# Optimization experiments

Measured on AMD Instinct MI355X. Metric: run time of the kernel, lower is better.

## Reference

```python
"""Hybrid bidirectional encoder layer (Griffin-style gated parallel branches).

Per layer (adaLN conditioning from c on every sub-layer):
  1. macaron half-step SwiGLU FFN (pre-RMSNorm, residual weight 1/2)
  2. token mixing: one combined input projection, columns partitioned into
       [Fourier channel groups | MLA q-latent | MLA kv-latent | MLA rotary key | 2 branch gates]
     branch A: real part of 2-D DFT over (positions, group channels) per channel group, linear map to D_MODEL
     branch B: multi-head latent attention (low-rank q and kv, decoupled shared rotary key), bidirectional,
               swept over 128-query blocks, projected to D_MODEL
     merge: per-channel sigmoid gates (one per branch) from the normalised input, sum, one output projection
  3. macaron half-step SwiGLU FFN
Final RMSNorm.

Inputs: x (BATCH, SEQ, D_MODEL) f32, c (BATCH, D_MODEL) f32, positions (BATCH, SEQ) int32,
per-layer weights stacked on a leading DEPTH axis. Output: (BATCH, SEQ, D_MODEL).
"""
import jax, jax.numpy as jnp
from jax import lax

D_MODEL = 1024
BATCH = 4
SEQ = 8192
DEPTH = 1

FOURIER_GROUPS = 4
FOURIER_WIDTH = D_MODEL // 2
FOURIER_GROUP_DIM = FOURIER_WIDTH // FOURIER_GROUPS
MLA_HEADS = 8
QK_NOPE_DIM = 64
QK_ROPE_DIM = 32
V_HEAD_DIM = (D_MODEL // 2) // MLA_HEADS
Q_LORA_RANK = 384
KV_LORA_RANK = 256
Q_BLOCK = 128
ROPE_THETA = 10000.0
D_FF = 2816
NORM_EPS = 1e-6
N_ADA = 9
W_IN_COLS = FOURIER_WIDTH + Q_LORA_RANK + KV_LORA_RANK + QK_ROPE_DIM + 2 * D_MODEL
SPLIT_1 = FOURIER_WIDTH
SPLIT_2 = SPLIT_1 + Q_LORA_RANK
SPLIT_3 = SPLIT_2 + KV_LORA_RANK
SPLIT_4 = SPLIT_3 + QK_ROPE_DIM


def rms_norm(x, g):
    x32 = x.astype(jnp.float32)
    y = x32 * lax.rsqrt(jnp.mean(x32 * x32, axis=-1, keepdims=True) + NORM_EPS)
    return (y * g.astype(jnp.float32)).astype(x.dtype)


def modulate(h, shift, scale):
    return h * (1 + scale[:, None, :]) + shift[:, None, :]


def swiglu(h, w_gate, w_up, w_down):
    return (jax.nn.silu(h @ w_gate) * (h @ w_up)) @ w_down


def rope_tables(positions):
    half = QK_ROPE_DIM // 2
    inv_freq = 1.0 / (ROPE_THETA ** (jnp.arange(half, dtype=jnp.float32) * 2.0 / QK_ROPE_DIM))
    ang = positions.astype(jnp.float32)[..., None] * inv_freq
    return jnp.cos(ang), jnp.sin(ang)


def apply_rope(x, cos, sin):
    x32 = x.astype(jnp.float32)
    x1, x2 = jnp.split(x32, 2, axis=-1)
    out = jnp.concatenate([x1 * cos - x2 * sin, x2 * cos + x1 * sin], axis=-1)
    return out.astype(x.dtype)


def fourier_mix(u):
    b, s, _ = u.shape
    ug = u.reshape(b, s, FOURIER_GROUPS, FOURIER_GROUP_DIM).astype(jnp.float32)
    f = jnp.fft.fft2(ug, axes=(1, 3), norm="ortho").real
    return f.reshape(b, s, FOURIER_WIDTH).astype(u.dtype)


def mla_attention(q_lat, kv_lat, k_rope, positions, q_norm, w_q_up, kv_norm, w_kv_up):
    b, s, _ = q_lat.shape
    q = (rms_norm(q_lat, q_norm) @ w_q_up).reshape(b, s, MLA_HEADS, QK_NOPE_DIM + QK_ROPE_DIM)
    kv = (rms_norm(kv_lat, kv_norm) @ w_kv_up).reshape(b, s, MLA_HEADS, QK_NOPE_DIM + V_HEAD_DIM)
    q_nope, q_rot = q[..., :QK_NOPE_DIM], q[..., QK_NOPE_DIM:]
    k_nope, v = kv[..., :QK_NOPE_DIM], kv[..., QK_NOPE_DIM:]
    cos, sin = rope_tables(positions)
    q_rot = apply_rope(q_rot, cos[:, :, None, :], sin[:, :, None, :])
    k_rot = apply_rope(k_rope, cos, sin)
    sm_scale = (QK_NOPE_DIM + QK_ROPE_DIM) ** -0.5
    q_nope = q_nope * sm_scale
    q_rot = q_rot * sm_scale
    n_blk = s // Q_BLOCK
    qn_b = q_nope.reshape(b, n_blk, Q_BLOCK, MLA_HEADS, QK_NOPE_DIM).transpose(1, 0, 2, 3, 4)
    qr_b = q_rot.reshape(b, n_blk, Q_BLOCK, MLA_HEADS, QK_ROPE_DIM).transpose(1, 0, 2, 3, 4)

    def attend(blk):
        qn_i, qr_i = blk
        scores = (jnp.einsum('bqhd,bkhd->bhqk', qn_i, k_nope)
                  + jnp.einsum('bqhr,bkr->bhqk', qr_i, k_rot))
        p = jax.nn.softmax(scores.astype(jnp.float32), axis=-1).astype(v.dtype)
        return jnp.einsum('bhqk,bkhd->bqhd', p, v)

    o = lax.map(attend, (qn_b, qr_b))
    return o.transpose(1, 0, 2, 3, 4).reshape(b, s, MLA_HEADS * V_HEAD_DIM)


def setup_inputs(seed: int = 0) -> dict:
    key = jax.random.key(seed)
    ks = jax.random.split(key, 24)
    f32 = jnp.float32

    def w(k, shape, fan_in, gain=1.0):
        return (jax.random.normal(k, shape, f32) * (gain * fan_in ** -0.5)).astype(f32)

    def gain(k, shape):
        return 1.0 + 0.02 * jax.random.normal(k, shape, f32)

    L, D = DEPTH, D_MODEL
    x = jax.random.normal(ks[0], (BATCH, SEQ, D), f32)
    c = jax.random.normal(ks[1], (BATCH, D), f32)
    offs = jax.random.randint(ks[2], (BATCH, 1), 0, 1024, dtype=jnp.int32)
    positions = (offs + jnp.arange(SEQ, dtype=jnp.int32)[None, :]).astype(jnp.int32)
    return {
        "x": x,
        "c": c,
        "positions": positions,
        "ada_w": w(ks[3], (L, D, N_ADA * D), D, 0.2),
        "ada_b": 0.02 * jax.random.normal(ks[4], (L, N_ADA * D), f32),
        "ffn1_norm": gain(ks[5], (L, D)),
        "ffn1_w_gate": w(ks[6], (L, D, D_FF), D),
        "ffn1_w_up": w(ks[7], (L, D, D_FF), D),
        "ffn1_w_down": w(ks[8], (L, D_FF, D), D_FF),
        "mix_norm": gain(ks[9], (L, D)),
        "w_in": w(ks[10], (L, D, W_IN_COLS), D),
        "q_norm": gain(ks[11], (L, Q_LORA_RANK)),
        "w_q_up": w(ks[12], (L, Q_LORA_RANK, MLA_HEADS * (QK_NOPE_DIM + QK_ROPE_DIM)), Q_LORA_RANK),
        "kv_norm": gain(ks[13], (L, KV_LORA_RANK)),
        "w_kv_up": w(ks[14], (L, KV_LORA_RANK, MLA_HEADS * (QK_NOPE_DIM + V_HEAD_DIM)), KV_LORA_RANK),
        "w_fourier_out": w(ks[15], (L, FOURIER_WIDTH, D), FOURIER_WIDTH),
        "w_mla_out": w(ks[16], (L, MLA_HEADS * V_HEAD_DIM, D), MLA_HEADS * V_HEAD_DIM),
        "w_out": w(ks[17], (L, D, D), D),
        "ffn2_norm": gain(ks[18], (L, D)),
        "ffn2_w_gate": w(ks[19], (L, D, D_FF), D),
        "ffn2_w_up": w(ks[20], (L, D, D_FF), D),
        "ffn2_w_down": w(ks[21], (L, D_FF, D), D_FF),
        "final_norm": gain(ks[22], (D,)),
    }


def reference(x, c, positions, ada_w, ada_b, ffn1_norm, ffn1_w_gate, ffn1_w_up, ffn1_w_down,
              mix_norm, w_in, q_norm, w_q_up, kv_norm, w_kv_up, w_fourier_out, w_mla_out, w_out,
              ffn2_norm, ffn2_w_gate, ffn2_w_up, ffn2_w_down, final_norm):
    c_act = jax.nn.silu(c)
    for l in range(DEPTH):
        mod = c_act @ ada_w[l] + ada_b[l]
        (sh1, sc1, g1, sh2, sc2, g2, sh3, sc3, g3) = jnp.split(mod, N_ADA, axis=-1)

        h = modulate(rms_norm(x, ffn1_norm[l]), sh1, sc1)
        x = x + 0.5 * g1[:, None, :] * swiglu(h, ffn1_w_gate[l], ffn1_w_up[l], ffn1_w_down[l])

        h = modulate(rms_norm(x, mix_norm[l]), sh2, sc2)
        z = h @ w_in[l]
        u_f, q_lat, kv_lat, k_rope, gate_logits = jnp.split(
            z, [SPLIT_1, SPLIT_2, SPLIT_3, SPLIT_4], axis=-1)
        y_a = fourier_mix(u_f) @ w_fourier_out[l]
        y_b = mla_attention(q_lat, kv_lat, k_rope, positions, q_norm[l], w_q_up[l],
                            kv_norm[l], w_kv_up[l]) @ w_mla_out[l]
        gate_a, gate_b = jnp.split(jax.nn.sigmoid(gate_logits), 2, axis=-1)
        y = (gate_a * y_a + gate_b * y_b) @ w_out[l]
        x = x + g2[:, None, :] * y

        h = modulate(rms_norm(x, ffn2_norm[l]), sh3, sc3)
        x = x + 0.5 * g3[:, None, :] * swiglu(h, ffn2_w_gate[l], ffn2_w_up[l], ffn2_w_down[l])
    return rms_norm(x, final_norm)
```

## Files before the change

### kernel.hip

```cpp
#include <hip/hip_runtime.h>
#include <cstdio>
#include <cstdint>

#define LAS __attribute__((address_space(3)))
#define GAS __attribute__((address_space(1)))
typedef unsigned short bf16_t;
typedef short bf16x8 __attribute__((ext_vector_type(8)));
typedef short s16x4 __attribute__((ext_vector_type(4)));
typedef float f32x4 __attribute__((ext_vector_type(4)));
typedef float f32x2 __attribute__((ext_vector_type(2)));
typedef float f32x16 __attribute__((ext_vector_type(16)));
typedef unsigned u32x4 __attribute__((ext_vector_type(4)));
typedef unsigned u32x2 __attribute__((ext_vector_type(2)));

#ifndef MK_SINGLE
#define MK_SINGLE 1
#endif

constexpr int BATCH = 4, SEQ = 8192, DM = 1024, MTOK = BATCH * SEQ, DFF = 2816, NADA = 9 * DM;
constexpr int NWIN = 3840;
constexpr int QLR = 384, KVLR = 256, NQ = 768, NKV = 1024, ZLW = 768;
constexpr float NORM_EPS = 1e-6f;
constexpr float SCQ = 0.10206207261596575f * 1.4426950408889634f;

// ... 233 lines not shown
#pragma unroll
          for (int ai = 0; ai < 2; ++ai)
#pragma unroll
            for (int m = 0; m < 4; ++m) { const int row = row0 + ai * HALF + m * 16; const f32x4 a = acc[ai][bj][m][0], b = acc[ai][bj][m][1];
              const f32x4 cs = *(const f32x4*)(rope + (size_t)row * 32 + 4 * fq), sn = *(const f32x4*)(rope + (size_t)row * 32 + 16 + 4 * fq);
              f32x4 oa, ob;
              oa[0] = a[0] * cs[0] - a[1] * sn[0]; oa[1] = a[1] * cs[0] + a[0] * sn[0]; oa[2] = a[2] * cs[1] - a[3] * sn[1]; oa[3] = a[3] * cs[1] + a[2] * sn[1];
              ob[0] = b[0] * cs[2] - b[1] * sn[2]; ob[1] = b[1] * cs[2] + b[0] * sn[2]; ob[2] = b[2] * cs[3] - b[3] * sn[3]; ob[3] = b[3] * cs[3] + b[2] * sn[3];
              *(u32x4*)(KR + (size_t)row * 32 + 8 * fq) = pack8(oa, ob); }
        }
      }
    }
  }
};
struct EpiQ { static constexpr bool PERM = true; bf16_t* Q; const float* rsq; const float* rope;
  __device__ __forceinline__ void operator()(const Acc& acc, const Unit& u, int wr, int wc, int fr, int fq) const {
    const int row0 = u.pm * BM + wr * 64 + fr;
#pragma unroll
    for (int ai = 0; ai < 2; ++ai)
#pragma unroll
      for (int m = 0; m < 4; ++m) { const unsigned row = (unsigned)(row0 + ai * HALF + m * 16); const float rs = rsqrtf(rsq[row] * (1.0f / QLR) + NORM_EPS);
#pragma unroll
        for (int bj = 0; bj < 2; ++bj) { const unsigned c0 = (unsigned)(u.pn * BM + bj * HALF + wc * 32 + 8 * fq), d = c0 % 96u;
          f32x4 a = acc[ai][bj][m][0] * rs, b = acc[ai][bj][m][1] * rs;
          if (d >= 64u) { const unsigned j0 = (d - 64u) >> 1; const f32x4 cs = *(const f32x4*)(rope + (row * 32u + j0)), sn = *(const f32x4*)(rope + (row * 32u + 16u + j0));
            f32x4 oa, ob;
            oa[0] = a[0] * cs[0] - a[1] * sn[0]; oa[1] = a[1] * cs[0] + a[0] * sn[0]; oa[2] = a[2] * cs[1] - a[3] * sn[1]; oa[3] = a[3] * cs[1] + a[2] * sn[1];
            ob[0] = b[0] * cs[2] - b[1] * sn[2]; ob[1] = b[1] * cs[2] + b[0] * sn[2]; ob[2] = b[2] * cs[3] - b[3] * sn[3]; ob[3] = b[3] * cs[3] + b[2] * sn[3];
            a = oa; b = ob; }
          *(u32x4*)(Q + (row * (unsigned)NQ + c0)) = pack8(a, b);
          asm volatile("" ::: "memory"); } }
  }
};
struct EpiKV { static constexpr bool PERM = true; bf16_t* KV; const float* rsq;
  __device__ __forceinline__ void operator()(const Acc& acc, const Unit& u, int wr, int wc, int fr, int fq) const {
    const int row0 = u.pm * BM + wr * 64 + fr;
#pragma unroll
    for (int ai = 0; ai < 2; ++ai)
#pragma unroll
      for (int m = 0; m < 4; ++m) { const int row = row0 + ai * HALF + m * 16; const float rs = rsqrtf(rsq[row] * (1.0f / KVLR) + NORM_EPS);
#pragma unroll
        for (int bj = 0; bj < 2; ++bj) { const int c0 = u.pn * BM + bj * HALF + wc * 32 + 8 * fq;
          *(u32x4*)(KV + (size_t)row * NKV + c0) = pack8(acc[ai][bj][m][0] * rs, acc[ai][bj][m][1] * rs); } }
  }
};
template <bool ADD, int GOFF> struct EpiMerge { static constexpr bool PERM = true; bf16_t* YM; const bf16_t* G;
  __device__ __forceinline__ void operator()(const Acc& acc, const Unit& u, int wr, int wc, int fr, int fq) const {
    const int row0 = u.pm * BM + wr * 64 + fr;
#pragma unroll
    for (int ai = 0; ai < 2; ++ai)
#pragma unroll
      for (int m = 0; m < 4; ++m) { const int row = row0 + ai * HALF + m * 16;
#pragma unroll
        for (int bj = 0; bj < 2; ++bj) { const int c0 = u.pn * BM + bj * HALF + wc * 32 + 8 * fq;
          const u32x4 gw = *(const u32x4*)(G + (size_t)row * 2048 + GOFF + c0);
          f32x4 a = acc[ai][bj][m][0], b = acc[ai][bj][m][1];
#ifndef DBG_NOGATE
          a[0] *= bf_lo(gw.x); a[1] *= bf_hi(gw.x); a[2] *= bf_lo(gw.y); a[3] *= bf_hi(gw.y); b[0] *= bf_lo(gw.z); b[1] *= bf_hi(gw.z); b[2] *= bf_lo(gw.w); b[3] *= bf_hi(gw.w);
#else
          a[0] += 1e-30f * bf_lo(gw.x);
#endif
          bf16_t* p = YM + (size_t)row * DM + c0;
          if (ADD) { const u32x4 t = *(const u32x4*)p;
            a[0] += bf_lo(t.x); a[1] += bf_hi(t.x); a[2] += bf_lo(t.y); a[3] += bf_hi(t.y); b[0] += bf_lo(t.z); b[1] += bf_hi(t.z); b[2] += bf_lo(t.w); b[3] += bf_hi(t.w); }
          *(u32x4*)p = pack8(a, b); } }
  }
};
}

namespace attn {
constexpr int SHM_V = 64 * 64 * 2, SHM_K = 64 * 256, LDS_BYTES = 2 * SHM_V + 2 * SHM_K + 8 * 64 * 4;
constexpr float THRL = 11.5f;
#define KSWZ(row, colB) ((row) * 256 + ((colB) ^ (((row) & 7) << 4)))
__device__ __forceinline__ int crow(int r, int hi) { return (r & 3) + 8 * (r >> 2) + 4 * hi; }
typedef short v4i16_t __attribute__((ext_vector_type(4)));
__device__ __forceinline__ s16x4 vtr(const LAS unsigned char* p) { return __builtin_bit_cast(s16x4, __builtin_amdgcn_ds_read_tr16_b64_v4i16((LAS v4i16_t*)p)); }
__device__ __forceinline__ int swap23(int k) { return (k & ~0xC) | ((k & 4) << 1) | ((k & 8) >> 1); }
__device__ __forceinline__ int v_rd_base(int lane) { return ((lane & 3) << 3) | (((lane >> 2) & 3) << 6) | (((lane >> 4) & 1) << 5) | (((lane >> 5) & 1) << 8); }
template <int NB> __device__ __forceinline__ int t_st(int k, int n) { const int kk = swap23(k); return ((kk >> 3) * NB + (n >> 5)) * 512 + ((kk & 7) * 32 + (n & 31)) * 2; }
template <int NB> __device__ __forceinline__ bf16x8 t_frag(const LAS unsigned char* base, int ks, int nb) {
  const s16x4 l = vtr(base + nb * 512 + ks * (1024 * NB)), h = vtr(base + nb * 512 + ks * (1024 * NB) + 512 * NB);
  return (bf16x8){l[0], l[1], l[2], l[3], h[0], h[1], h[2], h[3]};
}
__device__ __forceinline__ void partialSM(f32x16& p0, f32x16& p1, float& m_reg, float& mn, float& alpha) {
  float pmax = p0[0];
#pragma unroll
  for (int r = 1; r < 16; ++r) pmax = fmaxf(pmax, p0[r]);
#pragma unroll
  for (int r = 0; r < 16; ++r) pmax = fmaxf(pmax, p1[r]);
  { auto rr = __builtin_amdgcn_permlane32_swap(__float_as_uint(pmax), __float_as_uint(pmax), false, false);
    pmax = fmaxf(__uint_as_float(rr[0]), __uint_as_float(rr[1])); }
  if (__builtin_expect(__all(pmax - m_reg <= THRL), 1)) { mn = m_reg; alpha = 1.f; }
  else { mn = fmaxf(m_reg, pmax); alpha = __builtin_amdgcn_exp2f(m_reg - mn); m_reg = mn; }
#pragma unroll
  for (int r = 0; r < 16; ++r) { p0[r] -= mn; p1[r] -= mn; }
#pragma unroll
  for (int r = 0; r < 16; ++r) p0[r] = __builtin_amdgcn_exp2f(p0[r]);
}
__device__ __forceinline__ void finishSM(f32x16& p0, f32x16& p1, float alpha, float& l_reg, bf16x8& pa0, bf16x8& pa1, bf16x8& pa2, bf16x8& pa3) {
#pragma unroll
  for (int r = 0; r < 16; ++r) p1[r] = __builtin_amdgcn_exp2f(p1[r]);
  float ps = 0;
#pragma unroll
  for (int r = 0; r < 16; ++r) ps += p0[r];
#pragma unroll
  for (int r = 0; r < 16; ++r) ps += p1[r];
  { auto rr = __builtin_amdgcn_permlane32_swap(__float_as_uint(ps), __float_as_uint(ps), false, false);
    ps = __uint_as_float(rr[0]) + __uint_as_float(rr[1]); }
  l_reg = l_reg * alpha + ps;
#define PK4(P, BASE, OUT) do { unsigned a0 = cvt_pk_bf16(P[BASE + 0], P[BASE + 1]), a1 = cvt_pk_bf16(P[BASE + 2], P[BASE + 3]);   \
    unsigned b0 = cvt_pk_bf16(P[BASE + 4], P[BASE + 5]), b1 = cvt_pk_bf16(P[BASE + 6], P[BASE + 7]);                              \
    auto r0 = __builtin_amdgcn_permlane32_swap(a0, b0, false, false); auto r1 = __builtin_amdgcn_permlane32_swap(a1, b1, false, false); \
    u32x4 w = {r0[0], r1[0], r0[1], r1[1]}; OUT = __builtin_bit_cast(bf16x8, w); } while (0)
  PK4(p0, 0, pa0); PK4(p0, 8, pa1); PK4(p1, 0, pa2); PK4(p1, 8, pa3);
#undef PK4
}
__device__ __forceinline__ void qkt(f32x16& p0, f32x16& p1, const LAS unsigned char* Ks, const bf16x8* qr, int r32, int hi) {
  p0 = f32x16{}; p1 = f32x16{};
#pragma unroll
  for (int d0 = 0; d0 < 6; ++d0) { const int cb = (d0 * 16 + hi * 8) * 2;
    const bf16x8 b0 = *(const LAS bf16x8*)(Ks + KSWZ(r32, cb));
    const bf16x8 b1 = *(const LAS bf16x8*)(Ks + KSWZ(32 + r32, cb));
    p0 = __builtin_amdgcn_mfma_f32_32x32x16_bf16(b0, qr[d0], p0, 0, 0, 0);
    p1 = __builtin_amdgcn_mfma_f32_32x32x16_bf16(b1, qr[d0], p1, 0, 0, 0); }
}
__device__ __forceinline__ void pv2(f32x16* o, const LAS unsigned char* vb, bf16x8 pa0, bf16x8 pa1, bf16x8 pa2, bf16x8 pa3) {
#pragma unroll
  for (int d0 = 0; d0 < 2; ++d0) {
    const bf16x8 v0 = t_frag<2>(vb, 0, d0), v1 = t_frag<2>(vb, 1, d0), v2 = t_frag<2>(vb, 2, d0), v3 = t_frag<2>(vb, 3, d0);
    o[d0] = __builtin_amdgcn_mfma_f32_32x32x16_bf16(pa0, v0, o[d0], 0, 0, 0);
    o[d0] = __builtin_amdgcn_mfma_f32_32x32x16_bf16(pa1, v1, o[d0], 0, 0, 0);
    o[d0] = __builtin_amdgcn_mfma_f32_32x32x16_bf16(pa2, v2, o[d0], 0, 0, 0);
    o[d0] = __builtin_amdgcn_mfma_f32_32x32x16_bf16(pa3, v3, o[d0], 0, 0, 0);
  }
}
__device__ __forceinline__ unsigned f2bf(float f) { unsigned u = __float_as_uint(f); return (u + 0x7fffu + ((u >> 16) & 1u)) >> 16; }

__device__ __forceinline__ void attn_unit(int b, int h, int qb, const bf16_t* Q, const bf16_t* KV, const bf16_t* KR, bf16_t* O, LAS unsigned char* lds, const int wid) {
  const int lane = fresh_lane(), tid = wid * 64 + lane, r32 = lane & 31, hi = lane >> 5;
  LAS unsigned char* V_lds = lds; LAS unsigned char* K_lds = lds + 2 * SHM_V;
  LAS float* ws = (LAS float*)(lds + 2 * SHM_V + 2 * SHM_K) + wid * 64; LAS float* li_l = ws; LAS float* al_l = ws + 32;
  float m_reg = -1e30f, l_reg = 0; f32x16 o[2] = {}; bf16x8 qr[6];
  const size_t tok0 = (size_t)b * SEQ;
  const bf16_t* Qw = Q + (tok0 + qb * 256 + wid * 32 + r32) * NQ + h * 96 + hi * 8;
#pragma unroll
  for (int d0 = 0; d0 < 6; ++d0) qr[d0] = *(const bf16x8*)(Qw + d0 * 16);
  const int srow = tid >> 3, sch = tid & 7;
  const bf16_t* kp = KV + (tok0 + srow) * NKV + h * 128 + sch * 8; const bf16_t* vp = kp + 64; const bf16_t* rp = KR + (tok0 + srow) * 32 + sch * 4;
  const int kst = KSWZ(srow, sch * 16), vst = t_st<2>(srow, sch * 8), rst = KSWZ(srow, 128 + (sch >> 1) * 16) + (sch & 1) * 8;
  const LAS unsigned char* vb0 = V_lds + v_rd_base(lane);
  bf16x8 ksA, vsA, ksB, vsB; u32x2 rsA, rsB;
#define SLOAD(S, k0) do { ks##S = *(const bf16x8*)(kp + (size_t)(k0) * NKV); vs##S = *(const bf16x8*)(vp + (size_t)(k0) * NKV); rs##S = *(const u32x2*)(rp + (size_t)(k0) * 32); } while (0)
#define SWRITE(bf, S) do { *(LAS bf16x8*)(K_lds + (bf) * SHM_K + kst) = ks##S; *(LAS bf16x8*)(V_lds + (bf) * SHM_V + vst) = vs##S; *(LAS u32x2*)(K_lds + (bf) * SHM_K + rst) = rs##S; } while (0)
#define SWAIT() asm volatile("s_waitcnt vmcnt(3)" ::: "memory")
#define RESC(a) do { if (__any((a) < 1.f)) { if (hi == 0) al_l[r32] = (a); LDS_WAIT(); \
    _Pragma("unroll") for (int d = 0; d < 2; ++d) _Pragma("unroll") for (int r = 0; r < 16; ++r) o[d][r] *= al_l[crow(r, hi)]; } } while (0)
#define SBAR() __builtin_amdgcn_sched_barrier(0)
  f32x16 pA0, pA1, pB0, pB1; float mnA, mnB, alA, alB; bf16x8 pa0, pa1, pa2, pa3; constexpr int NT = SEQ / 64;
  SLOAD(A, 0); VM_WAIT(); SWRITE(0, A); __syncthreads();
  qkt(pA0, pA1, K_lds, qr, r32, hi); partialSM(pA0, pA1, m_reg, mnA, alA);
  SLOAD(B, 64); SLOAD(A, 128);
  SWAIT(); SWRITE(1, B); __syncthreads();
  for (int j = 1; j + 1 < NT; j += 2) {
    SBAR(); qkt(pB0, pB1, K_lds + SHM_K, qr, r32, hi);
    finishSM(pA0, pA1, alA, l_reg, pa0, pa1, pa2, pa3); SBAR();
    SLOAD(B, (j + 2) * 64); SBAR();
    pv2(o, vb0, pa0, pa1, pa2, pa3); partialSM(pB0, pB1, m_reg, mnB, alB);
    __syncthreads(); SWAIT(); SWRITE(0, A);
    RESC(alB); __syncthreads();
    SBAR(); qkt(pA0, pA1, K_lds, qr, r32, hi);
    finishSM(pB0, pB1, alB, l_reg, pa0, pa1, pa2, pa3); SBAR();
    if (j + 3 < NT) SLOAD(A, (j + 3) * 64); SBAR();
    pv2(o, vb0 + SHM_V, pa0, pa1, pa2, pa3); partialSM(pA0, pA1, m_reg, mnA, alA);
    __syncthreads(); SWAIT(); SWRITE(1, B);
    RESC(alA); __syncthreads();
  }
  SBAR(); qkt(pB0, pB1, K_lds + SHM_K, qr, r32, hi);
  finishSM(pA0, pA1, alA, l_reg, pa0, pa1, pa2, pa3); SBAR();
  pv2(o, vb0, pa0, pa1, pa2, pa3); partialSM(pB0, pB1, m_reg, mnB, alB);
  __syncthreads(); RESC(alB);
  finishSM(pB0, pB1, alB, l_reg, pa0, pa1, pa2, pa3); SBAR();
  pv2(o, vb0 + SHM_V, pa0, pa1, pa2, pa3);
  if (hi == 0) li_l[r32] = l_reg; LDS_WAIT();
  float rli[16];
#pragma unroll
  for (int r = 0; r < 16; ++r) rli[r] = __builtin_amdgcn_rcpf(li_l[crow(r, hi)]);
  bf16_t* Ow = O + (tok0 + qb * 256 + wid * 32) * 512 + h * 64;
#pragma unroll
  for (int r = 0; r < 16; ++r) { const int orow = crow(r, hi);
#pragma unroll
    for (int d0 = 0; d0 < 2; ++d0) Ow[(size_t)orow * 512 + d0 * 32 + r32] = (bf16_t)f2bf(o[d0][r] * rli[r]); }
  VM_WAIT(); __syncthreads();
#undef SLOAD
#undef SWRITE
#undef SWAIT
#undef RESC
#undef SBAR
}
}

namespace fft {
using attn::crow; using attn::t_st; using attn::t_frag; using attn::v_rd_base; using attn::f2bf;
__device__ __forceinline__ int am64(int row, int k) { return row * 128 + ((((k >> 3) ^ (row & 7))) << 4) + (k & 7) * 2; }
__device__ __forceinline__ int am128(int row, int k) { return row * 256 + ((((k >> 3) ^ (row & 15))) << 4) + (k & 7) * 2; }
constexpr int T_OFF = 0, A_OFF = 65536, TWL_OFF = 65536 + 24576;
__device__ __forceinline__ void stage1(const bf16_t* V, bf16_t* Y, const bf16_t* c64  , const float* tw, LAS unsigned char* lds, int first, int stride, const int wid) {
  const int lane = fresh_lane(), tid = wid * 64 + lane, r32 = lane & 31, hi = lane >> 5;
  LAS unsigned char* T = lds + T_OFF; LAS unsigned char* A = lds + A_OFF; LAS f32x2* twl = (LAS f32x2*)(lds + TWL_OFF);
#pragma unroll
  for (int i = 0; i < 3; ++i) { const int idx = tid + 512 * i, mi = idx >> 9, ch = idx & 511, row = ch >> 3, kc = ch & 7;
    *(LAS u32x4*)(A + mi * 8192 + am64(row, kc * 8)) = *(const u32x4*)(c64 + mi * 4096 + row * 64 + kc * 8); }
  u32x4 st[8];
#define F1_LOAD(u) do { const int b_ = (u) >> 8, b2_ = ((u) >> 1) & 127, hf_ = (u) & 1; \
    _Pragma("unroll") for (int i = 0; i < 8; ++i) { const int idx = tid + 512 * i, a = idx >> 6, n = (idx & 63) * 8; const int gcol = (n < 256) ? hf_ * 256 + n : 512 + hf_ * 256 + (n - 256); \
      st[i] = *(const u32x4*)(V + ((size_t)b_ * SEQ + 128 * a + b2_) * 1024 + gcol); } } while (0)
  int u = first; if (u >= 1024) return;
  F1_LOAD(u);
  for (;;) {
    const int b = u >> 8, b2 = (u >> 1) & 127, hf = u & 1;
#pragma unroll
    for (int i = 0; i < 8; ++i) { const int idx = tid + 512 * i, a = idx >> 6, n = (idx & 63) * 8; *(LAS u32x4*)(T + t_st<16>(a, n)) = st[i]; }
    if (tid < 64) twl[tid] = *(const f32x2*)(tw + ((size_t)tid * 128 + b2) * 2);
    __syncthreads();
    const int un = u + stride; if (un < 1024) F1_LOAD(un);
    const LAS unsigned char* tb = T + v_rd_base(lane);
    {
      asm volatile("" ::: "memory");
      const int nbr = wid, nbi = 8 + wid;
      f32x16 ar[2] = {}, ai[2] = {};
#pragma unroll
      for (int ks = 0; ks < 4; ++ks) {
        const bf16x8 Br = t_frag<16>(tb, ks, nbr), Bi = t_frag<16>(tb, ks, nbi);
#pragma unroll
        for (int mb = 0; mb < 2; ++mb) { const int off = am64(32 * mb + r32, 16 * ks + 8 * hi);
          const bf16x8 Ac = *(const LAS bf16x8*)(A + off), As = *(const LAS bf16x8*)(A + 8192 + off), An = *(const LAS bf16x8*)(A + 16384 + off);
          ar[mb] = __builtin_amdgcn_mfma_f32_32x32x16_bf16(Ac, Br, ar[mb], 0, 0, 0); ar[mb] = __builtin_amdgcn_mfma_f32_32x32x16_bf16(As, Bi, ar[mb], 0, 0, 0);
          ai[mb] = __builtin_amdgcn_mfma_f32_32x32x16_bf16(Ac, Bi, ai[mb], 0, 0, 0); ai[mb] = __builtin_amdgcn_mfma_f32_32x32x16_bf16(An, Br, ai[mb], 0, 0, 0); }
      }
      const int colr = hf * 256 + 32 * wid + r32;
#pragma unroll
      for (int mb = 0; mb < 2; ++mb)
#pragma unroll
        for (int r = 0; r < 16; ++r) { const int c = 32 * mb + crow(r, hi); const f32x2 t = twl[c]; const float yr = ar[mb][r], yi = ai[mb][r];
          bf16_t* dst = Y + (((size_t)b * 64 + c) * 128 + b2) * 1024 + colr;
          dst[0] = (bf16_t)f2bf(yr * t.x + yi * t.y); dst[512] = (bf16_t)f2bf(yi * t.x - yr * t.y); }
    }
    __syncthreads();
    if (un >= 1024) break; u = un;
  }
#undef F1_LOAD
}
__device__ __forceinline__ void stage2(const bf16_t* Y, bf16_t* F, const bf16_t* c128  , LAS unsigned char* lds, int first, int stride, const int wid) {
  const int lane = fresh_lane(), tid = wid * 64 + lane, r32 = lane & 31, hi = lane >> 5;
  LAS unsigned char* T = lds + T_OFF; LAS unsigned char* A = lds + A_OFF;
#pragma unroll
  for (int i = 0; i < 8; ++i) { const int idx = tid + 512 * i, mi = idx >> 11, ch = idx & 2047, row = ch >> 4, kc = ch & 15;
    *(LAS u32x4*)(A + mi * 32768 + am128(row, kc * 8)) = *(const u32x4*)(c128 + mi * 16384 + row * 128 + kc * 8); }
  u32x4 st[8];
#define F2_LOAD(u) do { const int b_ = (u) >> 8, c_ = ((u) >> 2) & 63, qt_ = (u) & 3; \
    _Pragma("unroll") for (int i = 0; i < 8; ++i) { const int idx = tid + 512 * i, row = idx >> 5, n = (idx & 31) * 8; const int gcol = (n < 128) ? qt_ * 128 + n : 512 + qt_ * 128 + (n - 128); \
      st[i] = *(const u32x4*)(Y + (((size_t)b_ * 64 + c_) * 128 + row) * 1024 + gcol); } } while (0)
  int u = first; if (u >= 1024) return;
  F2_LOAD(u);
  for (;;) {
    const int b = u >> 8, c = (u >> 2) & 63, qt = u & 3;
#pragma unroll
    for (int i = 0; i < 8; ++i) { const int idx = tid + 512 * i, row = idx >> 5, n = (idx & 31) * 8; *(LAS u32x4*)(T + t_st<8>(row, n)) = st[i]; }
    __syncthreads();
    const int un = u + stride; if (un < 1024) F2_LOAD(un);
// ... 170 lines not shown
      const double c4 = (j & 3) == 0 ? 1.0 : (j & 3) == 1 ? 0.5623413251903491 : (j & 3) == 2 ? 0.31622776601683794 : 0.1778279410038923;
      const double p10 = (j >> 2) == 0 ? 1.0 : (j >> 2) == 1 ? 0.1 : (j >> 2) == 2 ? 0.01 : 0.001;
      const float inv = (float)(c4 * p10); const float ang = (float)pos[tok] * inv;
      double t = (double)ang * 0.15915494309189535; t -= __builtin_floor(t); const float tf = (float)t;
      rope[(size_t)tok * 32 + j] = __builtin_amdgcn_cosf(tf); rope[(size_t)tok * 32 + 16 + j] = __builtin_amdgcn_sinf(tf); } }
  { float* tw = (float*)(ws + WS_TW);
    for (int e = gt; e < 64 * 128; e += NGT) { const int c = e >> 7, b2 = e & 127; const float t = (float)((c * b2) & 8191) * (1.0f / 8192.0f);
      tw[2 * e] = __builtin_amdgcn_cosf(t); tw[2 * e + 1] = __builtin_amdgcn_sinf(t); } }
  { bf16_t* c64 = (bf16_t*)(ws + WS_C64);
    for (int e = gt; e < 4096; e += NGT) { const int c = e >> 6, a = e & 63; const float t = (float)((c * a) & 63) * (1.0f / 64.0f);
      const float cs = __builtin_amdgcn_cosf(t) * 0.125f, sn = __builtin_amdgcn_sinf(t) * 0.125f;
      c64[e] = (bf16_t)attn::f2bf(cs); c64[4096 + e] = (bf16_t)attn::f2bf(sn); c64[8192 + e] = (bf16_t)attn::f2bf(-sn); } }
  { bf16_t* c128 = (bf16_t*)(ws + WS_C128);
    for (int e = gt; e < 16384; e += NGT) { const int d = e >> 7, b2 = e & 127; const float t = (float)((d * b2) & 127) * (1.0f / 128.0f);
      c128[e] = (bf16_t)attn::f2bf(__builtin_amdgcn_cosf(t) * 0.08838834764831845f); c128[16384 + e] = (bf16_t)attn::f2bf(__builtin_amdgcn_sinf(t) * 0.08838834764831845f); } }
  { u32x4* z = (u32x4*)((bf16_t*)(ws + WS_WIN) + (size_t)3744 * DM);
    for (int e = gt; e < 96 * DM / 8; e += NGT) z[e] = (u32x4){0u, 0u, 0u, 0u}; }
}
__device__ __forceinline__ void norm_mod_phase(const Frame& F, const float* x, const float* g, const float* mod_shift, const float* mod_scale, bf16_t* H) {
  const int gw = F.vcu * NWAVES + F.wave, NGW = F.G * NWAVES, lane = fresh_lane();
  for (int ch = gw; ch < MTOK / 16; ch += NGW) {
    const int row0 = ch * 16, b = row0 / SEQ;
    f32x4 av[4], bv[4];
#pragma unroll
    for (int j = 0; j < 4; ++j) { const int col = 4 * lane + 256 * j; const f32x4 gg = *(const f32x4*)(g + col), sc = *(const f32x4*)(mod_scale + (size_t)b * NADA + col);
      av[j] = gg * (1.0f + sc); bv[j] = *(const f32x4*)(mod_shift + (size_t)b * NADA + col); }
    for (int r = 0; r < 16; ++r) {
      const f32x4* xr = (const f32x4*)(x + (size_t)(row0 + r) * DM) + lane; f32x4 v[4]; float s = 0.f;
#pragma unroll
      for (int j = 0; j < 4; ++j) { v[j] = xr[64 * j]; s += (v[j][0] * v[j][0] + v[j][1] * v[j][1]) + (v[j][2] * v[j][2] + v[j][3] * v[j][3]); }
      const float rs = rsqrtf(wave_sum(s) * (1.0f / DM) + NORM_EPS);
      u32x2* o8 = (u32x2*)(H + (size_t)(row0 + r) * DM) + lane;
#pragma unroll
      for (int j = 0; j < 4; ++j) { const f32x4 y = v[j] * rs * av[j] + bv[j]; u32x2 w; w.x = cvt_pk_bf16(y[0], y[1]); w.y = cvt_pk_bf16(y[2], y[3]); o8[64 * j] = w; }
    }
  }
}
__device__ __forceinline__ void final_norm_phase(const Frame& F, float* x, const float* g) {
  const int gw = F.vcu * NWAVES + F.wave, NGW = F.G * NWAVES, lane = fresh_lane();
  f32x4 gv[4];
#pragma unroll
  for (int j = 0; j < 4; ++j) gv[j] = *(const f32x4*)(g + 4 * lane + 256 * j);
  for (int row = gw; row < MTOK; row += NGW) {
    f32x4* xr = (f32x4*)(x + (size_t)row * DM) + lane; f32x4 v[4]; float s = 0.f;
#pragma unroll
    for (int j = 0; j < 4; ++j) { v[j] = xr[64 * j]; s += (v[j][0] * v[j][0] + v[j][1] * v[j][1]) + (v[j][2] * v[j][2] + v[j][3] * v[j][3]); }
    const float rs = rsqrtf(wave_sum(s) * (1.0f / DM) + NORM_EPS);
#pragma unroll
    for (int j = 0; j < 4; ++j) xr[64 * j] = v[j] * rs * gv[j];
  }
}

constexpr int NPHASE = 14;
__global__ void __launch_bounds__(NWAVES * 64, 2) mk_fwd(Args args) {
  extern __shared__ __attribute__((aligned(16))) unsigned char lds_raw[];
  Frame F;
  F.lds = (LAS unsigned char*)lds_raw; F.wave = __builtin_amdgcn_readfirstlane(threadIdx.x >> 6);
  F.G = gridDim.x; { const int bx = blockIdx.x; F.vcu = (F.G % 8 == 0) ? (bx % 8) * (F.G / 8) + bx / 8 : bx; }
  F.in = args.in; F.out = args.out; F.ws = args.ws;
  unsigned char* ws = args.ws;
  for (int u = threadIdx.x; u < (LDS_BYTES - LDSCTL_OFF) / 4; u += NWAVES * 64) ((LAS unsigned*)(F.lds + LDSCTL_OFF))[u] = 0u;
  __syncthreads();
#if MK_SINGLE
  XcdBarrier bar = xcd_barrier_post((unsigned*)(ws + WS_CTL) + CW_BAR, (volatile LAS unsigned*)(F.lds + MISC_OFF) + 8);
#define GRID_BAR() xcd_barrier(bar)
#else
#define GRID_BAR() do {} while (0)
#endif
  const int lo = args.ph_lo, hi = args.ph_hi;
#ifndef PH_MASK
#define PH_MASK 0xFFFF
#endif
#define IN(k) (((PH_MASK >> (k)) & 1) && lo <= (k) && (k) < hi)
#define SEAM(k) do { if (IN(k) && IN((k) + 1)) GRID_BAR(); } while (0)
  const float* mod = (const float*)(ws + OFF_MOD);
  float* rsq_q = (float*)(ws + OFF_RSQQ); float* rsq_kv = (float*)(ws + OFF_RSQKV);
  const float* rope = (const float*)(ws + WS_ROPE);
  bf16_t* H = (bf16_t*)(ws + WS_H); bf16_t* ACT = (bf16_t*)(ws + WS_BIG);
  bf16_t* Vb = (bf16_t*)(ws + WS_V); bf16_t* Yb = (bf16_t*)(ws + WS_Y); bf16_t* Fb = (bf16_t*)(ws + WS_F); bf16_t* ZL = (bf16_t*)(ws + WS_ZL); bf16_t* Ob = (bf16_t*)(ws + WS_O);
  bf16_t* Qb = (bf16_t*)(ws + WS_H); bf16_t* KVb = (bf16_t*)(ws + WS_KV); bf16_t* KRb = (bf16_t*)(ws + WS_KR); bf16_t* GT = (bf16_t*)(ws + WS_GATES); bf16_t* YM = (bf16_t*)(ws + WS_H);
  const int cu = (int)blockIdx.x;

  if (IN(0)) { p0_prologue(F); } SEAM(0);
  if (IN(1)) { norm_mod_phase(F, F.in[0], F.in[5], mod + 0 * DM, mod + 1 * DM, H); } SEAM(1);
  if (IN(2)) { pg8::Gemm g{H, (const bf16_t*)(ws + WS_WGU1), MTOK, 2 * DFF, DM, DM, DM}; pg8::StaticOrder S; S.init(MTOK, 2 * DFF, F.G, cu);
    pg8::EpiSwiglu E{ACT}; pg8::gemm_phase(F.lds, g, S, E, F.wave); } SEAM(2);
  if (IN(3)) { pg8::Gemm g{ACT, (const bf16_t*)(ws + WS_WD1), MTOK, DM, DFF, DFF, DFF}; pg8::StaticOrder S; S.init(MTOK, DM, F.G, cu);
    pg8::EpiResid E{F.in[0], F.out, mod + 2 * DM, 0.5f}; pg8::gemm_phase(F.lds, g, S, E, F.wave); } SEAM(3);
  if (IN(4)) { norm_mod_phase(F, F.out, F.in[9], mod + 3 * DM, mod + 4 * DM, H); } SEAM(4);
  if (IN(5)) { pg8::Gemm g{H, (const bf16_t*)(ws + WS_WIN), MTOK, NWIN, DM, DM, DM}; pg8::StaticOrder S; S.init(MTOK, NWIN, F.G, cu);
    pg8::EpiWin E{Vb, GT, ZL, KRb, rsq_q, rsq_kv, rope}; pg8::gemm_phase(F.lds, g, S, E, F.wave); } SEAM(5);
#ifndef P6_PART
#define P6_PART 7
#endif
  if (IN(6)) {
    if (P6_PART & 1) { pg8::Gemm g{ZL, (const bf16_t*)(ws + WS_WQ), MTOK, NQ, QLR, ZLW, QLR}; pg8::StaticOrder S; S.init(MTOK, NQ, F.G, cu);
      pg8::EpiQ E{Qb, rsq_q, rope}; pg8::gemm_phase(F.lds, g, S, E, F.wave); }
    if (P6_PART & 2) { pg8::Gemm g{ZL + QLR, (const bf16_t*)(ws + WS_WKV), MTOK, NKV, KVLR, ZLW, KVLR}; pg8::StaticOrder S; S.init(MTOK, NKV, F.G, F.G - 1 - cu);
      pg8::EpiKV E{KVb, rsq_kv}; pg8::gemm_phase(F.lds, g, S, E, F.wave); }
    if (P6_PART & 4) fft::stage1(Vb, Yb, (const bf16_t*)(ws + WS_C64), (const float*)(ws + WS_TW), F.lds, F.vcu, F.G, F.wave);
  } SEAM(6);
  if (IN(7)) {
    fft::stage2(Yb, Fb, (const bf16_t*)(ws + WS_C128), F.lds, F.vcu, F.G, F.wave);
    { const int xl = F.vcu >> 5, qb = F.vcu & 31;
      for (int i = 0; i < 4; ++i) { const int bh = xl + 8 * i; if (F.G == 256) attn::attn_unit(bh >> 3, bh & 7, qb, Qb, KVb, KRb, Ob, F.lds, F.wave); }
      if (F.G != 256) for (int uu = cu; uu < 1024; uu += F.G) attn::attn_unit(uu >> 8, (uu >> 5) & 7, uu & 31, Qb, KVb, KRb, Ob, F.lds, F.wave); }
  } SEAM(7);
#ifndef MERGE_PART
#define MERGE_PART 3
#endif
  if (IN(8)) {
#ifndef DBG_SRC
#define DBG_SRC 0
#endif
    if (MERGE_PART & 1) { pg8::Gemm g{DBG_SRC == 1 ? Vb : DBG_SRC == 2 ? Yb : Fb, (const bf16_t*)(ws + WS_WF), MTOK, DM, 512, DBG_SRC ? 1024 : 512, 512}; pg8::StaticOrder S; S.init(MTOK, DM, F.G, cu);
      pg8::EpiMerge<false, 0> E{YM, GT}; pg8::gemm_phase(F.lds, g, S, E, F.wave); }
    if (MERGE_PART == 3) { pg8::Gemm g{Ob, (const bf16_t*)(ws + WS_WM), MTOK, DM, 512, 512, 512}; pg8::StaticOrder S; S.init(MTOK, DM, F.G, cu);
      pg8::EpiMerge<true, 1024> E{YM, GT}; pg8::gemm_phase(F.lds, g, S, E, F.wave); }
    if (MERGE_PART == 2) { pg8::Gemm g{Ob, (const bf16_t*)(ws + WS_WM), MTOK, DM, 512, 512, 512}; pg8::StaticOrder S; S.init(MTOK, DM, F.G, cu);
      pg8::EpiMerge<false, 1024> E{YM, GT}; pg8::gemm_phase(F.lds, g, S, E, F.wave); }
  } SEAM(8);
  if (IN(9)) { pg8::Gemm g{YM, (const bf16_t*)(ws + WS_WO), MTOK, DM, DM, DM, DM}; pg8::StaticOrder S; S.init(MTOK, DM, F.G, cu);
    pg8::EpiResid E{F.out, F.out, mod + 5 * DM, 1.0f}; pg8::gemm_phase(F.lds, g, S, E, F.wave); } SEAM(9);
  if (IN(10)) { norm_mod_phase(F, F.out, F.in[18], mod + 6 * DM, mod + 7 * DM, H); } SEAM(10);
  if (IN(11)) { pg8::Gemm g{H, (const bf16_t*)(ws + WS_WGU2), MTOK, 2 * DFF, DM, DM, DM}; pg8::StaticOrder S; S.init(MTOK, 2 * DFF, F.G, cu);
    pg8::EpiSwiglu E{ACT}; pg8::gemm_phase(F.lds, g, S, E, F.wave); } SEAM(11);
  if (IN(12)) { pg8::Gemm g{ACT, (const bf16_t*)(ws + WS_WD2), MTOK, DM, DFF, DFF, DFF}; pg8::StaticOrder S; S.init(MTOK, DM, F.G, cu);
    pg8::EpiResid E{F.out, F.out, mod + 8 * DM, 0.5f}; pg8::gemm_phase(F.lds, g, S, E, F.wave); } SEAM(12);
  if (IN(13)) { final_norm_phase(F, F.out, F.in[22]); }
#undef IN
#undef SEAM
}

extern "C" void kernel_launch(void* const* d_in, const int* in_sizes, int n_in, void* d_out, int out_size, void* d_ws, size_t ws_size, hipStream_t stream) {
  static int grid = 0;
  if (grid == 0) {
    if (n_in != 23 || in_sizes[0] != MTOK * DM || out_size != MTOK * DM || ws_size < WS_END) {
      fprintf(stderr, "kernel_launch: unexpected shapes n_in %d in0 %d out %d ws %zu (need >= %zu)\n", n_in, n_in > 0 ? in_sizes[0] : -1, out_size, ws_size, (size_t)WS_END); grid = -1; return; }
    int dev = 0, cus = 0;
    if (hipGetDevice(&dev) != hipSuccess || hipDeviceGetAttribute(&cus, hipDeviceAttributeMultiprocessorCount, dev) != hipSuccess) { grid = -1; return; }
    if (hipFuncSetAttribute((const void*)mk_fwd, hipFuncAttributeMaxDynamicSharedMemorySize, LDS_BYTES) != hipSuccess) { fprintf(stderr, "kernel_launch: hipFuncSetAttribute failed\n"); grid = -1; return; }
    grid = cus;
  }
  if (grid < 0) return;
  (void)hipMemsetAsync((char*)d_ws + WS_CTL, 0, CTL_ZERO_BYTES, stream);
  Args a{};
  for (int i = 0; i < 23; ++i) a.in[i] = (const float*)d_in[i];
  a.out = (float*)d_out; a.ws = (unsigned char*)d_ws;
#if MK_SINGLE
  a.ph_lo = 0; a.ph_hi = NPHASE;
  hipLaunchKernelGGL(mk_fwd, dim3(grid), dim3(NWAVES * 64), LDS_BYTES, stream, a);
#else
  for (int p = 0; p < NPHASE; ++p) { a.ph_lo = p; a.ph_hi = p + 1; hipLaunchKernelGGL(mk_fwd, dim3(grid), dim3(NWAVES * 64), LDS_BYTES, stream, a); }
#endif
}
```

Before: 2.620 ms.

## Fold max subtraction into QK MFMA and compute row sums via MFMA

The attention inner loop now seeds the QK^T MFMA accumulator with the negated running max, so the per-element max subtraction disappears. The running max is tracked as a relative offset. Row-sum reduction and the permlane swaps are replaced by extra MFMAs against a ones vector, and the P packing and V store layout drop the permlane shuffle. DUP macros that repeat phases for timing probes are also added but are off by default. The trade is more MFMA work and a changed accumulation layout, which carries numerical and correctness risk, in exchange for less VALU work in the softmax.

Result: no change. 2.582 ms (-1.5%).

```diff
diff --git a/kernel.hip b/kernel.hip
--- a/kernel.hip
+++ b/kernel.hip
@@ -339,49 +339,44 @@
   const s16x4 l = vtr(base + nb * 512 + ks * (1024 * NB)), h = vtr(base + nb * 512 + ks * (1024 * NB) + 512 * NB);
   return (bf16x8){l[0], l[1], l[2], l[3], h[0], h[1], h[2], h[3]};
 }
-__device__ __forceinline__ void partialSM(f32x16& p0, f32x16& p1, float& m_reg, float& mn, float& alpha) {
-  float pmax = p0[0];
-#pragma unroll
-  for (int r = 1; r < 16; ++r) pmax = fmaxf(pmax, p0[r]);
-#pragma unroll
-  for (int r = 0; r < 16; ++r) pmax = fmaxf(pmax, p1[r]);
+template <int NB> __device__ __forceinline__ int t_stn(int k, int n) { return ((k >> 3) * NB + (n >> 5)) * 512 + ((k & 7) * 32 + (n & 31)) * 2; }
+template <bool FIRST> __device__ __forceinline__ float partialSM(f32x16& p0, f32x16& p1, float& mhat, f32x16& negm) {
+  float a = fmaxf(fmaxf(p0[0], p0[1]), p0[2]), b = fmaxf(fmaxf(p1[0], p1[1]), p1[2]);
+#pragma unroll
+  for (int r = 3; r < 15; r += 2) { a = fmaxf(fmaxf(a, p0[r]), p0[r + 1]); b = fmaxf(fmaxf(b, p1[r]), p1[r + 1]); }
+  float pmax = fmaxf(fmaxf(a, b), fmaxf(p0[15], p1[15]));
   { auto rr = __builtin_amdgcn_permlane32_swap(__float_as_uint(pmax), __float_as_uint(pmax), false, false);
     pmax = fmaxf(__uint_as_float(rr[0]), __uint_as_float(rr[1])); }
-  if (__builtin_expect(__all(pmax - m_reg <= THRL), 1)) { mn = m_reg; alpha = 1.f; }
-  else { mn = fmaxf(m_reg, pmax); alpha = __builtin_amdgcn_exp2f(m_reg - mn); m_reg = mn; }
-#pragma unroll
-  for (int r = 0; r < 16; ++r) { p0[r] -= mn; p1[r] -= mn; }
+  float alpha = 1.f;
+  if (FIRST || !__builtin_expect(__all(pmax <= THRL), 1)) {
+    const float dl = FIRST ? pmax : fmaxf(pmax, 0.f);
+    mhat += dl;
+#pragma unroll
+    for (int r = 0; r < 16; ++r) { p0[r] -= dl; p1[r] -= dl; negm[r] = -mhat; }
+    if (!FIRST) alpha = __builtin_amdgcn_exp2f(-dl);
+  }
 #pragma unroll
   for (int r = 0; r < 16; ++r) p0[r] = __builtin_amdgcn_exp2f(p0[r]);
-}
-__device__ __forceinline__ void finishSM(f32x16& p0, f32x16& p1, float alpha, float& l_reg, bf16x8& pa0, bf16x8& pa1, bf16x8& pa2, bf16x8& pa3) {
+  return alpha;
+}
+__device__ __forceinline__ void finishSM(f32x16& p0, f32x16& p1, bf16x8& pa0, bf16x8& pa1, bf16x8& pa2, bf16x8& pa3) {
 #pragma unroll
   for (int r = 0; r < 16; ++r) p1[r] = __builtin_amdgcn_exp2f(p1[r]);
-  float ps = 0;
-#pragma unroll
-  for (int r = 0; r < 16; ++r) ps += p0[r];
-#pragma unroll
-  for (int r = 0; r < 16; ++r) ps += p1[r];
-  { auto rr = __builtin_amdgcn_permlane32_swap(__float_as_uint(ps), __float_as_uint(ps), false, false);
-    ps = __uint_as_float(rr[0]) + __uint_as_float(rr[1]); }
-  l_reg = l_reg * alpha + ps;
-#define PK4(P, BASE, OUT) do { unsigned a0 = cvt_pk_bf16(P[BASE + 0], P[BASE + 1]), a1 = cvt_pk_bf16(P[BASE + 2], P[BASE + 3]);   \
-    unsigned b0 = cvt_pk_bf16(P[BASE + 4], P[BASE + 5]), b1 = cvt_pk_bf16(P[BASE + 6], P[BASE + 7]);                              \
-    auto r0 = __builtin_amdgcn_permlane32_swap(a0, b0, false, false); auto r1 = __builtin_amdgcn_permlane32_swap(a1, b1, false, false); \
-    u32x4 w = {r0[0], r1[0], r0[1], r1[1]}; OUT = __builtin_bit_cast(bf16x8, w); } while (0)
-  PK4(p0, 0, pa0); PK4(p0, 8, pa1); PK4(p1, 0, pa2); PK4(p1, 8, pa3);
-#undef PK4
-}
-__device__ __forceinline__ void qkt(f32x16& p0, f32x16& p1, const LAS unsigned char* Ks, const bf16x8* qr, int r32, int hi) {
-  p0 = f32x16{}; p1 = f32x16{};
+#define PK8(P, BASE, OUT) do { u32x4 w = {cvt_pk_bf16(P[BASE + 0], P[BASE + 1]), cvt_pk_bf16(P[BASE + 2], P[BASE + 3]), cvt_pk_bf16(P[BASE + 4], P[BASE + 5]), cvt_pk_bf16(P[BASE + 6], P[BASE + 7])}; \
+    OUT = __builtin_bit_cast(bf16x8, w); } while (0)
+  PK8(p0, 0, pa0); PK8(p0, 8, pa1); PK8(p1, 0, pa2); PK8(p1, 8, pa3);
+#undef PK8
+}
+__device__ __forceinline__ void qkt(f32x16& p0, f32x16& p1, const LAS unsigned char* Ks, const bf16x8* qr, const f32x16& negm, int r32, int hi) {
 #pragma unroll
   for (int d0 = 0; d0 < 6; ++d0) { const int cb = (d0 * 16 + hi * 8) * 2;
     const bf16x8 b0 = *(const LAS bf16x8*)(Ks + KSWZ(r32, cb));
     const bf16x8 b1 = *(const LAS bf16x8*)(Ks + KSWZ(32 + r32, cb));
-    p0 = __builtin_amdgcn_mfma_f32_32x32x16_bf16(b0, qr[d0], p0, 0, 0, 0);
-    p1 = __builtin_amdgcn_mfma_f32_32x32x16_bf16(b1, qr[d0], p1, 0, 0, 0); }
-}
-__device__ __forceinline__ void pv2(f32x16* o, const LAS unsigned char* vb, bf16x8 pa0, bf16x8 pa1, bf16x8 pa2, bf16x8 pa3) {
+    if (d0 == 0) { p0 = __builtin_amdgcn_mfma_f32_32x32x16_bf16(b0, qr[0], negm, 0, 0, 0); p1 = __builtin_amdgcn_mfma_f32_32x32x16_bf16(b1, qr[0], negm, 0, 0, 0); }
+    else { p0 = __builtin_amdgcn_mfma_f32_32x32x16_bf16(b0, qr[d0], p0, 0, 0, 0); p1 = __builtin_amdgcn_mfma_f32_32x32x16_bf16(b1, qr[d0], p1, 0, 0, 0); } }
+}
+__device__ __forceinline__ void pv2(f32x16* o, f32x16& ol, const LAS unsigned char* vb, bf16x8 pa0, bf16x8 pa1, bf16x8 pa2, bf16x8 pa3) {
+  const bf16x8 ones = {0x3F80, 0x3F80, 0x3F80, 0x3F80, 0x3F80, 0x3F80, 0x3F80, 0x3F80};
 #pragma unroll
   for (int d0 = 0; d0 < 2; ++d0) {
     const bf16x8 v0 = t_frag<2>(vb, 0, d0), v1 = t_frag<2>(vb, 1, d0), v2 = t_frag<2>(vb, 2, d0), v3 = t_frag<2>(vb, 3, d0);
@@ -390,6 +385,10 @@
     o[d0] = __builtin_amdgcn_mfma_f32_32x32x16_bf16(pa2, v2, o[d0], 0, 0, 0);
     o[d0] = __builtin_amdgcn_mfma_f32_32x32x16_bf16(pa3, v3, o[d0], 0, 0, 0);
   }
+  ol = __builtin_amdgcn_mfma_f32_32x32x16_bf16(pa0, ones, ol, 0, 0, 0);
+  ol = __builtin_amdgcn_mfma_f32_32x32x16_bf16(pa1, ones, ol, 0, 0, 0);
+  ol = __builtin_amdgcn_mfma_f32_32x32x16_bf16(pa2, ones, ol, 0, 0, 0);
+  ol = __builtin_amdgcn_mfma_f32_32x32x16_bf16(pa3, ones, ol, 0, 0, 0);
 }
 __device__ __forceinline__ unsigned f2bf(float f) { unsigned u = __float_as_uint(f); return (u + 0x7fffu + ((u >> 16) & 1u)) >> 16; }
 
@@ -397,51 +396,50 @@
   const int lane = fresh_lane(), tid = wid * 64 + lane, r32 = lane & 31, hi = lane >> 5;
   LAS unsigned char* V_lds = lds; LAS unsigned char* K_lds = lds + 2 * SHM_V;
   LAS float* ws = (LAS float*)(lds + 2 * SHM_V + 2 * SHM_K) + wid * 64; LAS float* li_l = ws; LAS float* al_l = ws + 32;
-  float m_reg = -1e30f, l_reg = 0; f32x16 o[2] = {}; bf16x8 qr[6];
+  float mhat = 0.f; f32x16 o[2] = {}; f32x16 ol = {}; f32x16 negm = {}; bf16x8 qr[6];
   const size_t tok0 = (size_t)b * SEQ;
   const bf16_t* Qw = Q + (tok0 + qb * 256 + wid * 32 + r32) * NQ + h * 96 + hi * 8;
 #pragma unroll
   for (int d0 = 0; d0 < 6; ++d0) qr[d0] = *(const bf16x8*)(Qw + d0 * 16);
   const int srow = tid >> 3, sch = tid & 7;
   const bf16_t* kp = KV + (tok0 + srow) * NKV + h * 128 + sch * 8; const bf16_t* vp = kp + 64; const bf16_t* rp = KR + (tok0 + srow) * 32 + sch * 4;
-  const int kst = KSWZ(srow, sch * 16), vst = t_st<2>(srow, sch * 8), rst = KSWZ(srow, 128 + (sch >> 1) * 16) + (sch & 1) * 8;
+  const int kst = KSWZ(srow, sch * 16), vst = t_stn<2>(srow, sch * 8), rst = KSWZ(srow, 128 + (sch >> 1) * 16) + (sch & 1) * 8;
   const LAS unsigned char* vb0 = V_lds + v_rd_base(lane);
   bf16x8 ksA, vsA, ksB, vsB; u32x2 rsA, rsB;
 #define SLOAD(S, k0) do { ks##S = *(const bf16x8*)(kp + (size_t)(k0) * NKV); vs##S = *(const bf16x8*)(vp + (size_t)(k0) * NKV); rs##S = *(const u32x2*)(rp + (size_t)(k0) * 32); } while (0)
 #define SWRITE(bf, S) do { *(LAS bf16x8*)(K_lds + (bf) * SHM_K + kst) = ks##S; *(LAS bf16x8*)(V_lds + (bf) * SHM_V + vst) = vs##S; *(LAS u32x2*)(K_lds + (bf) * SHM_K + rst) = rs##S; } while (0)
 #define SWAIT() asm volatile("s_waitcnt vmcnt(3)" ::: "memory")
-#define RESC(a) do { if (__any((a) < 1.f)) { if (hi == 0) al_l[r32] = (a); LDS_WAIT(); \
-    _Pragma("unroll") for (int d = 0; d < 2; ++d) _Pragma("unroll") for (int r = 0; r < 16; ++r) o[d][r] *= al_l[crow(r, hi)]; } } while (0)
+#define RESC(a) do { if (__any((a) != 1.f)) { if (hi == 0) al_l[r32] = (a); LDS_WAIT(); \
+    _Pragma("unroll") for (int r = 0; r < 16; ++r) { const float f_ = al_l[crow(r, hi)]; o[0][r] *= f_; o[1][r] *= f_; ol[r] *= f_; } } } while (0)
 #define SBAR() __builtin_amdgcn_sched_barrier(0)
-  f32x16 pA0, pA1, pB0, pB1; float mnA, mnB, alA, alB; bf16x8 pa0, pa1, pa2, pa3; constexpr int NT = SEQ / 64;
+  f32x16 pA0, pA1, pB0, pB1; float alA, alB; bf16x8 pa0, pa1, pa2, pa3; constexpr int NT = SEQ / 64;
   SLOAD(A, 0); VM_WAIT(); SWRITE(0, A); __syncthreads();
-  qkt(pA0, pA1, K_lds, qr, r32, hi); partialSM(pA0, pA1, m_reg, mnA, alA);
+  qkt(pA0, pA1, K_lds, qr, negm, r32, hi); alA = partialSM<true>(pA0, pA1, mhat, negm);
   SLOAD(B, 64); SLOAD(A, 128);
   SWAIT(); SWRITE(1, B); __syncthreads();
   for (int j = 1; j + 1 < NT; j += 2) {
-    SBAR(); qkt(pB0, pB1, K_lds + SHM_K, qr, r32, hi);
-    finishSM(pA0, pA1, alA, l_reg, pa0, pa1, pa2, pa3); SBAR();
+    SBAR(); qkt(pB0, pB1, K_lds + SHM_K, qr, negm, r32, hi);
+    finishSM(pA0, pA1, pa0, pa1, pa2, pa3); SBAR();
     SLOAD(B, (j + 2) * 64); SBAR();
-    pv2(o, vb0, pa0, pa1, pa2, pa3); partialSM(pB0, pB1, m_reg, mnB, alB);
+    pv2(o, ol, vb0, pa0, pa1, pa2, pa3); alB = partialSM<false>(pB0, pB1, mhat, negm);
     __syncthreads(); SWAIT(); SWRITE(0, A);
     RESC(alB); __syncthreads();
-    SBAR(); qkt(pA0, pA1, K_lds, qr, r32, hi);
-    finishSM(pB0, pB1, alB, l_reg, pa0, pa1, pa2, pa3); SBAR();
+    SBAR(); qkt(pA0, pA1, K_lds, qr, negm, r32, hi);
+    finishSM(pB0, pB1, pa0, pa1, pa2, pa3); SBAR();
     if (j + 3 < NT) SLOAD(A, (j + 3) * 64); SBAR();
-    pv2(o, vb0 + SHM_V, pa0, pa1, pa2, pa3); partialSM(pA0, pA1, m_reg, mnA, alA);
+    pv2(o, ol, vb0 + SHM_V, pa0, pa1, pa2, pa3); alA = partialSM<false>(pA0, pA1, mhat, negm);
     __syncthreads(); SWAIT(); SWRITE(1, B);
     RESC(alA); __syncthreads();
   }
-  SBAR(); qkt(pB0, pB1, K_lds + SHM_K, qr, r32, hi);
-  finishSM(pA0, pA1, alA, l_reg, pa0, pa1, pa2, pa3); SBAR();
-  pv2(o, vb0, pa0, pa1, pa2, pa3); partialSM(pB0, pB1, m_reg, mnB, alB);
+  SBAR(); qkt(pB0, pB1, K_lds + SHM_K, qr, negm, r32, hi);
+  finishSM(pA0, pA1, pa0, pa1, pa2, pa3); SBAR();
+  pv2(o, ol, vb0, pa0, pa1, pa2, pa3); alB = partialSM<false>(pB0, pB1, mhat, negm);
   __syncthreads(); RESC(alB);
-  finishSM(pB0, pB1, alB, l_reg, pa0, pa1, pa2, pa3); SBAR();
-  pv2(o, vb0 + SHM_V, pa0, pa1, pa2, pa3);
-  if (hi == 0) li_l[r32] = l_reg; LDS_WAIT();
+  finishSM(pB0, pB1, pa0, pa1, pa2, pa3); SBAR();
+  pv2(o, ol, vb0 + SHM_V, pa0, pa1, pa2, pa3);
   float rli[16];
 #pragma unroll
-  for (int r = 0; r < 16; ++r) rli[r] = __builtin_amdgcn_rcpf(li_l[crow(r, hi)]);
+  for (int r = 0; r < 16; ++r) rli[r] = __builtin_amdgcn_rcpf(ol[r]);
   bf16_t* Ow = O + (tok0 + qb * 256 + wid * 32) * 512 + h * 64;
 #pragma unroll
   for (int r = 0; r < 16; ++r) { const int orow = crow(r, hi);
@@ -778,9 +776,12 @@
   const int cu = (int)blockIdx.x;
 
   if (IN(0)) { p0_prologue(F); } SEAM(0);
-  if (IN(1)) { norm_mod_phase(F, F.in[0], F.in[5], mod + 0 * DM, mod + 1 * DM, H); } SEAM(1);
-  if (IN(2)) { pg8::Gemm g{H, (const bf16_t*)(ws + WS_WGU1), MTOK, 2 * DFF, DM, DM, DM}; pg8::StaticOrder S; S.init(MTOK, 2 * DFF, F.G, cu);
-    pg8::EpiSwiglu E{ACT}; pg8::gemm_phase(F.lds, g, S, E, F.wave); } SEAM(2);
+#ifndef DUP
+#define DUP 0
+#endif
+  if (IN(1)) { for (int rep = 0; rep < 1 + ((DUP >> 0) & 1); ++rep) norm_mod_phase(F, F.in[0], F.in[5], mod + 0 * DM, mod + 1 * DM, H); } SEAM(1);
+  if (IN(2)) { for (int rep = 0; rep < 1 + ((DUP >> 1) & 1); ++rep) { pg8::Gemm g{H, (const bf16_t*)(ws + WS_WGU1), MTOK, 2 * DFF, DM, DM, DM}; pg8::StaticOrder S; S.init(MTOK, 2 * DFF, F.G, cu);
+    pg8::EpiSwiglu E{ACT}; pg8::gemm_phase(F.lds, g, S, E, F.wave); } } SEAM(2);
   if (IN(3)) { pg8::Gemm g{ACT, (const bf16_t*)(ws + WS_WD1), MTOK, DM, DFF, DFF, DFF}; pg8::StaticOrder S; S.init(MTOK, DM, F.G, cu);
     pg8::EpiResid E{F.in[0], F.out, mod + 2 * DM, 0.5f}; pg8::gemm_phase(F.lds, g, S, E, F.wave); } SEAM(3);
   if (IN(4)) { norm_mod_phase(F, F.out, F.in[9], mod + 3 * DM, mod + 4 * DM, H); } SEAM(4);
@@ -794,12 +795,12 @@
       pg8::EpiQ E{Qb, rsq_q, rope}; pg8::gemm_phase(F.lds, g, S, E, F.wave); }
     if (P6_PART & 2) { pg8::Gemm g{ZL + QLR, (const bf16_t*)(ws + WS_WKV), MTOK, NKV, KVLR, ZLW, KVLR}; pg8::StaticOrder S; S.init(MTOK, NKV, F.G, F.G - 1 - cu);
       pg8::EpiKV E{KVb, rsq_kv}; pg8::gemm_phase(F.lds, g, S, E, F.wave); }
-    if (P6_PART & 4) fft::stage1(Vb, Yb, (const bf16_t*)(ws + WS_C64), (const float*)(ws + WS_TW), F.lds, F.vcu, F.G, F.wave);
+    if (P6_PART & 4) for (int rep = 0; rep < 1 + ((DUP >> 2) & 1); ++rep) fft::stage1(Vb, Yb, (const bf16_t*)(ws + WS_C64), (const float*)(ws + WS_TW), F.lds, F.vcu, F.G, F.wave);
   } SEAM(6);
   if (IN(7)) {
-    fft::stage2(Yb, Fb, (const bf16_t*)(ws + WS_C128), F.lds, F.vcu, F.G, F.wave);
+    for (int rep = 0; rep < 1 + ((DUP >> 3) & 1); ++rep) fft::stage2(Yb, Fb, (const bf16_t*)(ws + WS_C128), F.lds, F.vcu, F.G, F.wave);
     { const int xl = F.vcu >> 5, qb = F.vcu & 31;
-      for (int i = 0; i < 4; ++i) { const int bh = xl + 8 * i; if (F.G == 256) attn::attn_unit(bh >> 3, bh & 7, qb, Qb, KVb, KRb, Ob, F.lds, F.wave); }
+      for (int i = 0; i < 4 * (1 + ((DUP >> 4) & 1)); ++i) { const int bh = xl + 8 * (i & 3); if (F.G == 256) attn::attn_unit(bh >> 3, bh & 7, qb, Qb, KVb, KRb, Ob, F.lds, F.wave); }
       if (F.G != 256) for (int uu = cu; uu < 1024; uu += F.G) attn::attn_unit(uu >> 8, (uu >> 5) & 7, uu & 31, Qb, KVb, KRb, Ob, F.lds, F.wave); }
   } SEAM(7);
 #ifndef MERGE_PART
```
